# Optimization experiments

Hardware: AMD Instinct MI355X
Metric: run time of the kernel (lower is better)

Reference implementation:

```python
"""Two-layer hybrid decoder trunk (interleaved + parallel head groups).

Layer 0 (even): RMSNorm -> one combined input projection partitioned into
  gated linear attention (GLA, chunked) heads and forgetting-attention (FoX) heads
  -> concat -> one output projection -> residual; RMSNorm -> SwiGLU -> residual.
Layer 1 (odd): RMSNorm -> one combined input projection partitioned into
  Griffin RG-LRU channel blocks (short conv + real-gated recurrence, GeLU gate branch)
  and stick-breaking attention heads -> concat -> one output projection -> residual;
  RMSNorm -> SwiGLU -> residual.
Final RMSNorm.
Input x: (BATCH, SEQ, D_MODEL) float32. Output: (BATCH, SEQ, D_MODEL).
No positional encoding anywhere: order enters only through causal decays / recurrence.
"""
import jax, jax.numpy as jnp
from jax import lax
import numpy as np

D_MODEL = 4096
BATCH = 4
SEQ = 2048
DEPTH = 2

MIX_WIDTH = D_MODEL
EPS = 1e-6
Q_BLOCK = 128
GLA_HEADS = 4
GLA_DK = D_MODEL // 16
GLA_DV = D_MODEL // 8
GLA_QK = GLA_HEADS * GLA_DK
GLA_V = GLA_HEADS * GLA_DV
GLA_GATE_RANK = 16
GLA_GATE_TAU = 16.0
GLA_CHUNK = 64
FOX_HEAD_DIM = 128
FOX_W = MIX_WIDTH // 2
FOX_HEADS = FOX_W // FOX_HEAD_DIM
RG_WIDTH = MIX_WIDTH // 2
RG_BLOCK = 256
RG_BLOCKS = RG_WIDTH // RG_BLOCK
RG_CONV = 4
RG_C = 8.0
SB_HEAD_DIM = 128
SB_W = MIX_WIDTH // 2
SB_HEADS = SB_W // SB_HEAD_DIM
D_FF = -(-8 * D_MODEL // (3 * 256)) * 256
N_EVEN = (DEPTH + 1) // 2
N_ODD = DEPTH // 2
AB_SIZES = (GLA_QK, GLA_QK, GLA_V, GLA_V, GLA_GATE_RANK, FOX_W, FOX_W, FOX_W, FOX_HEADS)
CD_SIZES = (RG_WIDTH, RG_WIDTH, SB_W, SB_W, SB_W)
AB_IN = sum(AB_SIZES)
CD_IN = sum(CD_SIZES)
AB_OUT = GLA_V + FOX_W
CD_OUT = RG_WIDTH + SB_W


def rmsnorm(x, g):
    xf = x.astype(jnp.float32)
    y = xf * lax.rsqrt(jnp.mean(xf * xf, axis=-1, keepdims=True) + EPS)
    return (y * g.astype(jnp.float32)).astype(x.dtype)


def split_cols(t, sizes):
    idx = [int(v) for v in np.cumsum(sizes)[:-1]]
    return jnp.split(t, idx, axis=-1)


def gla_chunked(q, k, v, log_a):
    B, S, H, K = q.shape
    V = v.shape[-1]
    n = S // GLA_CHUNK

    def to_chunks(t):
        return t.reshape(B, n, GLA_CHUNK, H, t.shape[-1]).transpose(1, 0, 3, 2, 4).astype(jnp.float32)

    qc, kc, vc, ac = to_chunks(q), to_chunks(k), to_chunks(v), to_chunks(log_a)
    bc = jnp.cumsum(ac, axis=-2)
    causal = jnp.tril(jnp.ones((GLA_CHUNK, GLA_CHUNK), bool))

    def step(state, inp):
        qi, ki, vi, bi = inp
        inter = jnp.einsum('bhtk,bhkv->bhtv', qi * jnp.exp(bi), state)
        diff = bi[:, :, :, None, :] - bi[:, :, None, :, :]
        decay = jnp.exp(jnp.where(causal[:, :, None], diff, -jnp.inf))
        scores = jnp.einsum('bhtk,bhsk,bhtsk->bhts', qi, ki, decay)
        intra = jnp.einsum('bhts,bhsv->bhtv', scores, vi)
        b_last = bi[:, :, -1:, :]
        k_dec = ki * jnp.exp(b_last - bi)
        state = jnp.exp(b_last[:, :, 0, :])[..., None] * state + jnp.einsum('bhsk,bhsv->bhkv', k_dec, vi)
        return state, inter + intra

    state0 = jnp.zeros((B, H, K, V), jnp.float32)
    _, out = lax.scan(step, state0, (qc, kc, vc, bc))
    return out.transpose(1, 0, 3, 2, 4).reshape(B, S, H, V)


def forgetting_attention(q, k, v, log_f):
    B, S, H, Dh = q.shape
    n = S // Q_BLOCK
    c = jnp.cumsum(log_f.astype(jnp.float32), axis=1).transpose(0, 2, 1)
    qb = q.reshape(B, n, Q_BLOCK, H, Dh).transpose(1, 0, 2, 3, 4)
    cb = c.reshape(B, H, n, Q_BLOCK).transpose(2, 0, 1, 3)
    pos_k = jnp.arange(S)
    scale = Dh ** -0.5

    def block(args):
        qi, ci, i = args
        pos_q = i * Q_BLOCK + jnp.arange(Q_BLOCK)
        logits = (jnp.einsum('bqhd,bkhd->bhqk', qi, k).astype(jnp.float32) * scale
                  + ci[:, :, :, None] - c[:, :, None, :])
        logits = jnp.where(pos_k[None, :] <= pos_q[:, None], logits, -jnp.inf)
        p = jax.nn.softmax(logits, axis=-1)
        return jnp.einsum('bhqk,bkhd->bqhd', p.astype(v.dtype), v)

    out = lax.map(block, (qb, cb, jnp.arange(n)))
    return out.transpose(1, 0, 2, 3, 4).reshape(B, S, H, Dh)


def stick_breaking_attention(q, k, v):
    B, S, H, Dh = q.shape
    n = S // Q_BLOCK
    qb = q.reshape(B, n, Q_BLOCK, H, Dh).transpose(1, 0, 2, 3, 4)
    pos_k = jnp.arange(S)
    scale = Dh ** -0.5

    def block(args):
        qi, i = args
        pos_q = i * Q_BLOCK + jnp.arange(Q_BLOCK)
        mask = (pos_k[None, :] < pos_q[:, None])[None, None]
        z = jnp.einsum('bqhd,bkhd->bhqk', qi, k).astype(jnp.float32) * scale
        log_beta = jax.nn.log_sigmoid(z)
        log_1m = jnp.where(mask, jax.nn.log_sigmoid(-z), 0.0)
        suffix = lax.cumsum(log_1m, axis=3, reverse=True) - log_1m
        a = jnp.where(mask, jnp.exp(log_beta + suffix), 0.0)
        return jnp.einsum('bhqk,bkhd->bqhd', a.astype(v.dtype), v)

    out = lax.map(block, (qb, jnp.arange(n)))
    return out.transpose(1, 0, 2, 3, 4).reshape(B, S, H, Dh)


def rg_lru_branch(xb, conv_w, conv_b, w_x, b_x, w_a, b_a, lam):
    B, S, W = xb.shape
    xc = lax.conv_general_dilated(xb, conv_w[:, None, :].astype(xb.dtype), window_strides=(1,),
                                  padding=[(RG_CONV - 1, 0)], dimension_numbers=('NWC', 'WIO', 'NWC'),
                                  feature_group_count=W) + conv_b
    xg = xc.reshape(B, S, RG_BLOCKS, RG_BLOCK)
    gate_x = jax.nn.sigmoid(jnp.einsum('bsgi,gij->bsgj', xg, w_x).reshape(B, S, W) + b_x)
    gate_a = jax.nn.sigmoid(jnp.einsum('bsgi,gij->bsgj', xg, w_a).reshape(B, S, W) + b_a)
    log_a = -RG_C * gate_a.astype(jnp.float32) * jax.nn.softplus(-lam.astype(jnp.float32))
    a = jnp.exp(log_a)
    u = jnp.sqrt(-jnp.expm1(2.0 * log_a)) * (gate_x * xc).astype(jnp.float32)

    def combine(left, right):
        a_l, b_l = left
        a_r, b_r = right
        return a_l * a_r, a_r * b_l + b_r

    _, h = lax.associative_scan(combine, (a, u), axis=1)
    return h.astype(xb.dtype)


def even_mixer(u, w_in, gla_w_gate_up, gla_b_gate, gla_norm, fox_b_f, w_out):
    B, S, _ = u.shape
    proj = u @ w_in
    gq, gk, gv, gg, glr, fq, fk, fv, ff = split_cols(proj, AB_SIZES)
    gq = gq.reshape(B, S, GLA_HEADS, GLA_DK) * (GLA_DK ** -0.5)
    gk = gk.reshape(B, S, GLA_HEADS, GLA_DK)
    gv = gv.reshape(B, S, GLA_HEADS, GLA_DV)
    log_alpha = jax.nn.log_sigmoid((glr @ gla_w_gate_up + gla_b_gate).astype(jnp.float32)) / GLA_GATE_TAU
    log_alpha = log_alpha.reshape(B, S, GLA_HEADS, GLA_DK)
    o_gla = gla_chunked(gq, gk, gv, log_alpha).astype(u.dtype)
    o_gla = rmsnorm(o_gla, gla_norm) * jax.nn.silu(gg.reshape(B, S, GLA_HEADS, GLA_DV))
    o_gla = o_gla.reshape(B, S, GLA_V)
    fq = fq.reshape(B, S, FOX_HEADS, FOX_HEAD_DIM)
    fk = fk.reshape(B, S, FOX_HEADS, FOX_HEAD_DIM)
    fv = fv.reshape(B, S, FOX_HEADS, FOX_HEAD_DIM)
    log_f = jax.nn.log_sigmoid((ff + fox_b_f).astype(jnp.float32))
    o_fox = forgetting_attention(fq, fk, fv, log_f).reshape(B, S, FOX_W)
    return jnp.concatenate([o_gla, o_fox], axis=-1) @ w_out


def odd_mixer(u, w_in, conv_w, conv_b, w_x, b_x, w_a, b_a, lam, w_out):
    B, S, _ = u.shape
    proj = u @ w_in
    ry, rx, sq, sk, sv = split_cols(proj, CD_SIZES)
    o_rg = rg_lru_branch(rx, conv_w, conv_b, w_x, b_x, w_a, b_a, lam) * jax.nn.gelu(ry)
    sq = sq.reshape(B, S, SB_HEADS, SB_HEAD_DIM)
    sk = sk.reshape(B, S, SB_HEADS, SB_HEAD_DIM)
    sv = sv.reshape(B, S, SB_HEADS, SB_HEAD_DIM)
    o_sb = stick_breaking_attention(sq, sk, sv).reshape(B, S, SB_W)
    return jnp.concatenate([o_rg, o_sb], axis=-1) @ w_out


def swiglu(u, w_gate, w_up, w_down):
    return (jax.nn.silu(u @ w_gate) * (u @ w_up)) @ w_down


def setup_inputs(seed: int = 0) -> dict:
    key = jax.random.key(seed)
    ks = jax.random.split(key, 24)
    f32 = jnp.float32

    def nrm(k, shape, fan_in):
        return jax.random.normal(k, shape, f32) * (fan_in ** -0.5)

    def gain(k, shape):
        return 1.0 + 0.02 * jax.random.normal(k, shape, f32)

    def small(k, shape):
        return 0.01 * jax.random.normal(k, shape, f32)

    u = jax.random.uniform(ks[21], (N_ODD, RG_WIDTH), f32, minval=0.9, maxval=0.999)
    p = u ** (1.0 / RG_C)
    rg_lambda = jnp.log(p) - jnp.log1p(-p)
    return {
        'x': jax.random.normal(ks[0], (BATCH, SEQ, D_MODEL), f32),
        'norm_mix': gain(ks[1], (DEPTH, D_MODEL)),
        'norm_ffn': gain(ks[2], (DEPTH, D_MODEL)),
        'ffn_w_gate': nrm(ks[3], (DEPTH, D_MODEL, D_FF), D_MODEL),
        'ffn_w_up': nrm(ks[4], (DEPTH, D_MODEL, D_FF), D_MODEL),
        'ffn_w_down': nrm(ks[5], (DEPTH, D_FF, D_MODEL), D_FF),
        'ab_w_in': nrm(ks[6], (N_EVEN, D_MODEL, AB_IN), D_MODEL),
        'gla_w_gate_up': nrm(ks[7], (N_EVEN, GLA_GATE_RANK, GLA_QK), GLA_GATE_RANK),
        'gla_b_gate': small(ks[8], (N_EVEN, GLA_QK)),
        'gla_norm': gain(ks[9], (N_EVEN, GLA_DV)),
        'fox_b_f': 3.0 + 0.5 * jax.random.normal(ks[10], (N_EVEN, FOX_HEADS), f32),
        'ab_w_out': nrm(ks[11], (N_EVEN, AB_OUT, D_MODEL), AB_OUT),
        'cd_w_in': nrm(ks[12], (N_ODD, D_MODEL, CD_IN), D_MODEL),
        'rg_conv_w': nrm(ks[13], (N_ODD, RG_CONV, RG_WIDTH), RG_CONV),
        'rg_conv_b': small(ks[14], (N_ODD, RG_WIDTH)),
        'rg_w_x': nrm(ks[15], (N_ODD, RG_BLOCKS, RG_BLOCK, RG_BLOCK), RG_BLOCK),
        'rg_b_x': small(ks[16], (N_ODD, RG_WIDTH)),
        'rg_w_a': nrm(ks[17], (N_ODD, RG_BLOCKS, RG_BLOCK, RG_BLOCK), RG_BLOCK),
        'rg_b_a': small(ks[18], (N_ODD, RG_WIDTH)),
        'rg_lambda': rg_lambda,
        'cd_w_out': nrm(ks[19], (N_ODD, CD_OUT, D_MODEL), CD_OUT),
        'final_norm': gain(ks[20], (D_MODEL,)),
    }


def reference(x, norm_mix, norm_ffn, ffn_w_gate, ffn_w_up, ffn_w_down, ab_w_in, gla_w_gate_up,
              gla_b_gate, gla_norm, fox_b_f, ab_w_out, cd_w_in, rg_conv_w, rg_conv_b, rg_w_x,
              rg_b_x, rg_w_a, rg_b_a, rg_lambda, cd_w_out, final_norm):
    h = x
    for layer in range(DEPTH):
        i = layer // 2
        u = rmsnorm(h, norm_mix[layer])
        if layer % 2 == 0:
            h = h + even_mixer(u, ab_w_in[i], gla_w_gate_up[i], gla_b_gate[i], gla_norm[i],
                               fox_b_f[i], ab_w_out[i])
        else:
            h = h + odd_mixer(u, cd_w_in[i], rg_conv_w[i], rg_conv_b[i], rg_w_x[i], rg_b_x[i],
                              rg_w_a[i], rg_b_a[i], rg_lambda[i], cd_w_out[i])
        u = rmsnorm(h, norm_ffn[layer])
        h = h + swiglu(u, ffn_w_gate[layer], ffn_w_up[layer], ffn_w_down[layer])
    return rmsnorm(h, final_norm)
```

## Files before the change

### kernel.hip

```cpp
#include <hip/hip_runtime.h>
#include <cstdio>
#include <cstdint>

#define LAS __attribute__((address_space(3)))
#define GAS __attribute__((address_space(1)))
typedef unsigned short bf16_t;
typedef short bf16x8 __attribute__((ext_vector_type(8)));
typedef short s16x4 __attribute__((ext_vector_type(4)));
typedef float f32x4 __attribute__((ext_vector_type(4)));
typedef float f32x2 __attribute__((ext_vector_type(2)));
typedef float f32x16 __attribute__((ext_vector_type(16)));
typedef unsigned u32x4 __attribute__((ext_vector_type(4)));
typedef unsigned u32x2 __attribute__((ext_vector_type(2)));

constexpr int DM = 4096, NB = 4, SEQ = 2048, MTOK = NB * SEQ;
constexpr int DFF = 11008;
constexpr int AB_MAIN = 12288;
constexpr int AB_IN = 12320, CD_IN = 10240;
constexpr int PJ_GQ = 0, PJ_GK = 1024, PJ_GV = 2048, PJ_GG = 4096, PJ_FQ = 6144, PJ_FK = 8192, PJ_FV = 10240;
constexpr int PJ_RY = 0, PJ_RX = 2048, PJ_SQ = 4096, PJ_SK = 6144, PJ_SV = 8192;
constexpr float EPS = 1e-6f;

__device__ __forceinline__ unsigned cvt_pk_bf16(float lo, float hi) { unsigned r; asm volatile("v_cvt_pk_bf16_f32 %0, %1, %2" : "=v"(r) : "v"(lo), "v"(hi)); return r; }
__device__ __forceinline__ float bf2f(bf16_t v) { return __uint_as_float(((unsigned)v) << 16); }
__device__ __forceinline__ float bflo(unsigned w) { return __uint_as_float(w << 16); }
__device__ __forceinline__ float bfhi(unsigned w) { return __uint_as_float(w & 0xffff0000u); }
__device__ __forceinline__ bf16_t f2bf(float f) { return (bf16_t)(cvt_pk_bf16(f, 0.f) & 0xffffu); }
__device__ __forceinline__ int crow(int r, int hi) { return (r & 3) + 8 * (r >> 2) + 4 * hi; }
__device__ __forceinline__ bf16x8 pack8(float a0, float a1, float a2, float a3, float a4, float a5, float a6, float a7) {
    u32x4 w = {cvt_pk_bf16(a0, a1), cvt_pk_bf16(a2, a3), cvt_pk_bf16(a4, a5), cvt_pk_bf16(a6, a7)}; return __builtin_bit_cast(bf16x8, w); }
__device__ __forceinline__ float wave_sum(float v) {
#pragma unroll
    for (int o = 1; o < 64; o <<= 1) v += __shfl_xor(v, o);
    return v; }
__device__ __forceinline__ float log_sigmoid_acc(float x) { return fminf(x, 0.f) - log1pf(expf(-fabsf(x))); }
#define LDS_WAIT() asm volatile("s_waitcnt lgkmcnt(0)" ::: "memory")
#define VM_WAIT() asm volatile("s_waitcnt vmcnt(0)" ::: "memory")
#define MFMA32(a, b, c) __builtin_amdgcn_mfma_f32_32x32x16_bf16((a), (b), (c), 0, 0, 0)
typedef LAS const char* lds_cptr;
__device__ __forceinline__ s16x4 vtr(lds_cptr p) { return __builtin_bit_cast(s16x4, __builtin_amdgcn_ds_read_tr16_b64_v4i16((LAS s16x4*)p)); }
__device__ __forceinline__ bf16x8 cat4(s16x4 lo, s16x4 hi) { bf16x8 r; r[0] = lo[0]; r[1] = lo[1]; r[2] = lo[2]; r[3] = lo[3]; r[4] = hi[0]; r[5] = hi[1]; r[6] = hi[2]; r[7] = hi[3]; return r; }

namespace pg8 {
#define PG8_LAS __attribute__((address_space(3)))
typedef unsigned short bf16_t;
typedef short bf16x8 __attribute__((ext_vector_type(8)));
typedef float f32x4 __attribute__((ext_vector_type(4)));
typedef unsigned u32x4 __attribute__((ext_vector_type(4)));
constexpr int BM = 256, BK = 64, HALF = 128, HTB = HALF * BK * 2  , STAGE_BYTES = 8 * HTB, NXCD = 8, WGM = 8;

__host__ __device__ __forceinline__ int lds_byte(int r, int c) { const int st = (r >> 4) * 2 + (c >> 5), rr = r & 15, cc = c & 31, ob = rr * 64 + cc * 2; return st * 1024 + (ob ^ (((ob >> 9) & 1) << 5)); }
__host__ __device__ __forceinline__ void stage_rc(int b, int& R, int& C) { const int st = b / 1024, sb = b % 1024, swz = sb ^ (((sb >> 9) & 1) << 5); R = (st >> 1) * 16 + swz / 64; C = (st & 1) * 32 + (swz % 64) / 2; }
__host__ __device__ __forceinline__ int perm32(int rho) { const int n = rho >> 4, i = rho & 15; return 8 * (i >> 2) + 4 * n + (i & 3); }

struct Unit { int pm, pn; };
struct Gemm { const bf16_t* A; const bf16_t* Bt; int M, N, K; };

struct StaticOrder {
    int nM, nN, nwg, G, c;
    __host__ __device__ void init(int M, int N, int G_, int c_) { nM = M / BM; nN = N / BM; nwg = nM * nN; G = G_; c = c_; }
    __host__ __device__ bool next(int i, Unit& u) const {
        const long L = (long)i * G + c; if (L >= nwg) return false;
        int wgid = (int)L; { const int q = nwg / NXCD, r = nwg % NXCD, xcd = wgid % NXCD, off = wgid / NXCD; wgid = (xcd < r ? xcd * (q + 1) : r * (q + 1) + (xcd - r) * q) + off; }
        const int nig = WGM * nN, gid = wgid / nig, fm = gid * WGM, gsz = (nM - fm) < WGM ? (nM - fm) : WGM;
        u.pm = fm + ((wgid % nig) % gsz); u.pn = (wgid % nig) / gsz; return true;
    }
    __device__ __forceinline__ void a_ready(const Unit&) const {}
    __device__ __forceinline__ void done(const Unit&) const {}
};
__device__ __forceinline__ unsigned cvt_pk_bf16(float lo, float hi) { unsigned r; asm volatile("v_cvt_pk_bf16_f32 %0, %1, %2" : "=v"(r) : "v"(lo), "v"(hi)); return r; }
constexpr float RMS_EPS = 1e-6f, RMS_INV_D = 1.0f / 4096.0f;

template <bool SCALE> struct EpiBf16 {
    static constexpr bool PERM = true, AFTER_DRAIN = false;
    bf16_t* O; int ldc; const float* ssq;
    __device__ __forceinline__ void operator()(const f32x4 (&acc)[2][2][4][2], const Unit& u, int wr, int wc, int fr, int fq) const {
        const int row0 = u.pm * BM + wr * 64 + fr, col0 = u.pn * BM + wc * 32 + 8 * fq;
#pragma unroll
        for (int ai = 0; ai < 2; ++ai)
#pragma unroll
            for (int m = 0; m < 4; ++m) { const int row = row0 + ai * HALF + m * 16; bf16_t* rowp = O + (size_t)row * ldc + col0;
                float rs = 1.0f; if (SCALE) rs = __builtin_amdgcn_rsqf(ssq[row] * RMS_INV_D + RMS_EPS);
#pragma unroll
                for (int bj = 0; bj < 2; ++bj) { const f32x4 v0 = acc[ai][bj][m][0] * rs, v1 = acc[ai][bj][m][1] * rs;
                    u32x4 w; w.x = cvt_pk_bf16(v0[0], v0[1]); w.y = cvt_pk_bf16(v0[2], v0[3]); w.z = cvt_pk_bf16(v1[0], v1[1]); w.w = cvt_pk_bf16(v1[2], v1[3]);
                    *(u32x4*)(rowp + bj * HALF) = w; } }
    }
};
struct EpiRes {
    static constexpr bool PERM = false, AFTER_DRAIN = false;
    const float* base; float* out; int ldc; bf16_t* hb; float* ssq;
    __device__ __forceinline__ void operator()(const f32x4 (&acc)[2][2][4][2], const Unit& u, int wr, int wc, int fr, int fq) const {
        const int row0 = u.pm * BM + wr * 64 + fr, col0 = u.pn * BM + wc * 32 + 4 * fq;
#pragma unroll
        for (int ai = 0; ai < 2; ++ai)
#pragma unroll
            for (int m = 0; m < 4; ++m) { const int row = row0 + ai * HALF + m * 16; const size_t off = (size_t)row * ldc + col0; float q = 0.f;
#pragma unroll
                for (int bj = 0; bj < 2; ++bj)
#pragma unroll
                    for (int n = 0; n < 2; ++n) { const f32x4 bs = *(const f32x4*)(base + off + bj * HALF + n * 16); const f32x4 v = bs + acc[ai][bj][m][n]; *(f32x4*)(out + off + bj * HALF + n * 16) = v;
                        q += (v[0] * v[0] + v[1] * v[1]) + (v[2] * v[2] + v[3] * v[3]);
                        if (hb) { u32x2 w; w.x = cvt_pk_bf16(v[0], v[1]); w.y = cvt_pk_bf16(v[2], v[3]); *(u32x2*)(hb + off + bj * HALF + n * 16) = w; } }
                q += __shfl_xor(q, 16); q += __shfl_xor(q, 32);
                if (fq == 0) atomicAdd(ssq + row, q);
                asm volatile("" ::: "memory"); }
    }
};
struct EpiSwiGLU {
    static constexpr bool PERM = true, AFTER_DRAIN = false;
    bf16_t* O; int ldc; const float* ssq;
    __device__ __forceinline__ void operator()(const f32x4 (&acc)[2][2][4][2], const Unit& u, int wr, int wc, int fr, int fq) const {
        const int row0 = u.pm * BM + wr * 64 + fr, col0 = u.pn * HALF + wc * 32 + 8 * fq;
#pragma unroll
        for (int ai = 0; ai < 2; ++ai)
#pragma unroll
            for (int m = 0; m < 4; ++m) { const int row = row0 + ai * HALF + m * 16; bf16_t* rowp = O + (size_t)row * ldc + col0; float a[8];
                const float rs = __builtin_amdgcn_rsqf(ssq[row] * RMS_INV_D + RMS_EPS);
#pragma unroll
                for (int n = 0; n < 2; ++n)
#pragma unroll
                    for (int i = 0; i < 4; ++i) { const float g = acc[ai][0][m][n][i] * rs, up = acc[ai][1][m][n][i] * rs; a[4 * n + i] = g * up * __builtin_amdgcn_rcpf(1.0f + __expf(-g)); }
                u32x4 w; w.x = cvt_pk_bf16(a[0], a[1]); w.y = cvt_pk_bf16(a[2], a[3]); w.z = cvt_pk_bf16(a[4], a[5]); w.w = cvt_pk_bf16(a[6], a[7]);
                *(u32x4*)rowp = w; }
    }
};

template <class Epi, class Sched, bool ALIGN_EPI = false, bool SP2 = false>
__device__ __forceinline__ void gemm_phase(PG8_LAS unsigned char* lds, const Gemm g, const Sched& S, const Epi& E) {
    const int tid = threadIdx.x, wid = __builtin_amdgcn_readfirstlane(tid >> 6), lane = tid & 63, wr = wid >> 2, wc = wid & 3, fr = lane & 15, fq = lane >> 4;
    const int K = g.K, nt = K / BK;
    unsigned voffA[2], voffB[2];
#pragma unroll
    for (int i = 0; i < 2; ++i) { int R, C; stage_rc(tid * 16 + i * 8192, R, C); const int Rb = Epi::PERM ? ((R & ~31) + perm32(R & 31)) : R;
        voffA[i] = (unsigned)(R * K + C) * 2u; voffB[i] = (unsigned)(Rb * K + C) * 2u; }
    const size_t kstep = (size_t)(BK * 2);
    const size_t hstep = (size_t)HALF * K * 2;
    const size_t tstep = 2 * hstep;
    const unsigned ldsw = (unsigned)wid * 1024u;
    const int aoff = lds_byte(wr * 64 + fr, fq * 8), boff = lds_byte(wc * 32 + fr, fq * 8);
#define PG8_SA(b, h) (((b) * 2 + (h)) * HTB)
#define PG8_SB(b, h) ((4 + (b) * 2 + (h)) * HTB)
#define PG8_STAGE(bufoff, gbase, voff) do { _Pragma("unroll") for (int _i = 0; _i < 2; ++_i) \
        __builtin_amdgcn_global_load_lds((const unsigned*)((const char*)(gbase) + (voff)[_i]), (PG8_LAS unsigned*)(lds + (bufoff) + ldsw + _i * 8192), 16, 0, 0); } while (0)
#define PG8_LDA(dst, b, h) do { _Pragma("unroll") for (int m = 0; m < 4; ++m) _Pragma("unroll") for (int k = 0; k < 2; ++k) dst[m][k] = *(const PG8_LAS bf16x8*)(lds + PG8_SA(b, h) + aoff + m * 2048 + k * 1024); } while (0)
#define PG8_LDB(dst, b, h) do { _Pragma("unroll") for (int n = 0; n < 2; ++n) _Pragma("unroll") for (int k = 0; k < 2; ++k) dst[n][k] = *(const PG8_LAS bf16x8*)(lds + PG8_SB(b, h) + boff + n * 2048 + k * 1024); } while (0)
#define PG8_MMA(ai, bj, At, Bt) do { __builtin_amdgcn_s_setprio(1); _Pragma("unroll") for (int m = 0; m < 4; ++m) _Pragma("unroll") for (int n = 0; n < 2; ++n) _Pragma("unroll") for (int k = 0; k < 2; ++k) \
        acc[ai][bj][m][n] = __builtin_amdgcn_mfma_f32_16x16x32_bf16(Bt[n][k], At[m][k], acc[ai][bj][m][n], 0, 0, 0); __builtin_amdgcn_s_setprio(0); } while (0)
#define PG8_WAIT_V(n) asm volatile("s_waitcnt vmcnt(" #n ")" ::: "memory")
#define PG8_WAIT_L(n) asm volatile("s_waitcnt lgkmcnt(" #n ")" ::: "memory")
#define PG8_BAR __builtin_amdgcn_s_barrier()
#define PG8_SCHED __builtin_amdgcn_sched_barrier(0)
    Unit cur, nxt; int ui = 0;
    if (!S.next(0, cur)) return;
    f32x4 acc[2][2][4][2];
#pragma unroll
    for (int a = 0; a < 2; ++a)
#pragma unroll
        for (int b = 0; b < 2; ++b)
#pragma unroll
            for (int m = 0; m < 4; ++m)
#pragma unroll
                for (int n = 0; n < 2; ++n) acc[a][b][m][n] = (f32x4){0.f, 0.f, 0.f, 0.f};
    bf16x8 At[4][2], B0[2][2], B1[2][2];
    const char* cA = (const char*)g.A + (size_t)cur.pm * tstep; const char* cB = (const char*)g.Bt + (size_t)cur.pn * tstep;
    S.a_ready(cur);
    if constexpr (SP2) {
        PG8_STAGE(PG8_SB(0, 0), cB, voffB); PG8_STAGE(PG8_SB(0, 1), cB + hstep, voffB); PG8_STAGE(PG8_SA(0, 0), cA, voffA); PG8_STAGE(PG8_SA(0, 1), cA + hstep, voffA);
        if (wr == 1) PG8_BAR;
        PG8_WAIT_V(2); PG8_BAR;
        PG8_STAGE(PG8_SB(1, 0), cB + kstep, voffB); PG8_STAGE(PG8_SA(1, 0), cA + kstep, voffA); PG8_STAGE(PG8_SB(1, 1), cB + hstep + kstep, voffB);
// ... 148 lines not shown
constexpr size_t WS_SMALL32 = 1208 * MiB, WS_CF = 1209 * MiB, WS_QT = 1210 * MiB, WS_KDT = 1226 * MiB, WS_PM = 1242 * MiB, WS_GDEC = 1246 * MiB, WS_ORAW = 1247 * MiB, WS_SSQ = 1311 * MiB;
constexpr size_t WS_END = 1313 * MiB;
constexpr int CW_BAR = 4096, CW_SSQ = 131072;

constexpr int RING_BYTES = 131072;
constexpr int LDSCTL_OFF = RING_BYTES, MISC_OFF = LDSCTL_OFF + 320;
constexpr int LDS_BYTES = 147456;
constexpr int NWAVES = 8, NTHR = 512;

struct Params {
    const float *x, *norm_mix, *norm_ffn, *ffn_w_gate, *ffn_w_up, *ffn_w_down, *ab_w_in, *gla_w_gate_up, *gla_b_gate, *gla_norm, *fox_b_f, *ab_w_out,
                *cd_w_in, *rg_conv_w, *rg_conv_b, *rg_w_x, *rg_b_x, *rg_w_a, *rg_b_a, *rg_lambda, *cd_w_out, *final_norm;
    float* out; unsigned char* ws; int ph_lo, ph_hi;
};

__device__ __forceinline__ void tr_item(const float* W, int ldn, int K, int n_src0, bf16_t* WT, int row_dst0, LAS float* scr, int kb, int lane, const float* gain = nullptr) {
    const int k0 = 64 * kb, c = lane & 7;
    f32x4 g0 = {1.f, 1.f, 1.f, 1.f}, g1 = {1.f, 1.f, 1.f, 1.f};
    if (gain) { g0 = *(const f32x4*)(gain + k0 + 8 * c); g1 = *(const f32x4*)(gain + k0 + 8 * c + 4); }
#pragma unroll 8
    for (int i = 0; i < 32; ++i) { const int kk = 2 * i + (lane >> 5); scr[kk * 33 + (lane & 31)] = W[(size_t)(k0 + kk) * ldn + n_src0 + (lane & 31)]; }
    LDS_WAIT(); asm volatile("" ::: "memory");
#pragma unroll
    for (int j = 0; j < 4; ++j) { const int n = (lane >> 3) + 8 * j; const LAS float* s = scr + (8 * c) * 33 + n;
        u32x4 o; o.x = cvt_pk_bf16(s[0 * 33] * g0.x, s[1 * 33] * g0.y); o.y = cvt_pk_bf16(s[2 * 33] * g0.z, s[3 * 33] * g0.w); o.z = cvt_pk_bf16(s[4 * 33] * g1.x, s[5 * 33] * g1.y); o.w = cvt_pk_bf16(s[6 * 33] * g1.z, s[7 * 33] * g1.w);
        *(u32x4*)(WT + (size_t)(row_dst0 + n) * K + k0 + 8 * c) = o; }
    LDS_WAIT(); asm volatile("" ::: "memory");
}
#define TR_JOB(W_, ldn_, K_, nsrc0_, ncols_, WT_, rdst0_, gain_) { constexpr int nnb_ = (ncols_) / 32, nit_ = ((K_) / 64) * nnb_; \
    if (r < nit_) { const int kb_ = r / nnb_, nb_ = r % nnb_; tr_item((W_), (ldn_), (K_), (nsrc0_) + 32 * nb_, (WT_), (rdst0_) + 32 * nb_, scr, kb_, lane, (gain_)); continue; } r -= nit_; }
#define TR_JOB_GU(W_, WT_, off_, gain_) { constexpr int nnb_ = DFF / 32, nit_ = (DM / 64) * nnb_; \
    if (r < nit_) { const int kb_ = r / nnb_, nb_ = r % nnb_, c0_ = 32 * nb_; tr_item((W_), DFF, DM, c0_, (WT_), 256 * (c0_ / 128) + (c0_ % 128) + (off_), scr, kb_, lane, (gain_)); continue; } r -= nit_; }

__device__ __forceinline__ void rms_row_bf16(const float* xrow, const float* g, bf16_t* orow, int lane) {
    const f32x4* xr = (const f32x4*)xrow + lane; const f32x4* gr = (const f32x4*)g + lane;
    f32x4 v[16]; float s = 0.f;
#pragma unroll
    for (int j = 0; j < 16; ++j) { v[j] = xr[64 * j]; s += (v[j].x * v[j].x + v[j].y * v[j].y) + (v[j].z * v[j].z + v[j].w * v[j].w); }
    const float rstd = 1.0f / sqrtf(wave_sum(s) * (1.0f / DM) + EPS);
    u32x2* o8 = (u32x2*)orow + lane;
#pragma unroll
    for (int j = 0; j < 16; ++j) { const f32x4 gg = gr[64 * j]; u32x2 w; w.x = cvt_pk_bf16(v[j].x * rstd * gg.x, v[j].y * rstd * gg.y); w.y = cvt_pk_bf16(v[j].z * rstd * gg.z, v[j].w * rstd * gg.w); o8[64 * j] = w; }
}
__device__ __forceinline__ void rms_row_f32(const float* xrow, const float* g, float* orow, int lane) {
    const f32x4* xr = (const f32x4*)xrow + lane; const f32x4* gr = (const f32x4*)g + lane;
    f32x4 v[16]; float s = 0.f;
#pragma unroll
    for (int j = 0; j < 16; ++j) { v[j] = xr[64 * j]; s += (v[j].x * v[j].x + v[j].y * v[j].y) + (v[j].z * v[j].z + v[j].w * v[j].w); }
    const float rstd = 1.0f / sqrtf(wave_sum(s) * (1.0f / DM) + EPS);
    f32x4* o = (f32x4*)orow + lane;
#pragma unroll
    for (int j = 0; j < 16; ++j) { const f32x4 gg = gr[64 * j]; o[64 * j] = v[j] * rstd * gg; }
}
__device__ __forceinline__ void phase_final_norm(const float* H, const float* ssq, const float* g, float* out, int gw, int ngw, int lane) {
    const f32x4* gr = (const f32x4*)g + lane;
    for (int m = gw; m < MTOK; m += ngw) { const float rstd = 1.0f / sqrtf(ssq[m] * (1.0f / DM) + EPS);
        const f32x4* xr = (const f32x4*)(H + (size_t)m * DM) + lane; f32x4* o = (f32x4*)(out + (size_t)m * DM) + lane;
#pragma unroll
        for (int j = 0; j < 16; ++j) o[64 * j] = xr[64 * j] * rstd * gr[64 * j]; }
}
__device__ __forceinline__ void phase_rms_bf16(const float* src, const float* g, bf16_t* dst, int gw, int ngw, int lane) {
    for (int m = gw; m < MTOK; m += ngw) rms_row_bf16(src + (size_t)m * DM, g, dst + (size_t)m * DM, lane);
}

__device__ __forceinline__ void phase_p0(const Params& p, LAS unsigned char* lds, int gw, int ngw, int wave, int lane) {
    unsigned char* ws = p.ws;
    LAS float* scr = (LAS float*)(lds + wave * 8704);
    bf16_t* WAB_IN = (bf16_t*)(ws + WS_WAB_IN); bf16_t* WAB_OUT = (bf16_t*)(ws + WS_WAB_OUT); bf16_t* WGU0 = (bf16_t*)(ws + WS_WGU0); bf16_t* WDN0 = (bf16_t*)(ws + WS_WDN0);
    bf16_t* WCD_IN = (bf16_t*)(ws + WS_WCD_IN); bf16_t* WCD_OUT = (bf16_t*)(ws + WS_WCD_OUT); bf16_t* WGU1 = (bf16_t*)(ws + WS_WGU1); bf16_t* WDN1 = (bf16_t*)(ws + WS_WDN1);
    bf16_t* WRG = (bf16_t*)(ws + WS_WRG);
    constexpr int I_AB = (DM / 64) * (6144 / 32), I_SQ = (DM / 64) * (DM / 32), I_CD = (DM / 64) * (CD_IN / 32), I_GU = (DM / 64) * (DFF / 32), I_DN = (DFF / 64) * (DM / 32), I_RG = 16 * (256 / 64) * (256 / 32);
    constexpr int NITEMS = 2 * I_AB + 2 * I_SQ + I_CD + 4 * I_GU + 2 * I_DN + I_RG;
    for (int it = gw; it < NITEMS; it += ngw) {
        int r = it;
        TR_JOB(p.ab_w_in, AB_IN, DM, 0, 6144, WAB_IN, 0, nullptr)
        TR_JOB(p.ab_w_in, AB_IN, DM, 6160, 6144, WAB_IN, 6144, nullptr)
        TR_JOB(p.ab_w_out, DM, DM, 0, DM, WAB_OUT, 0, nullptr)
        TR_JOB_GU(p.ffn_w_gate, WGU0, 0, p.norm_ffn)
        TR_JOB_GU(p.ffn_w_up, WGU0, 128, p.norm_ffn)
        TR_JOB(p.ffn_w_down, DM, DFF, 0, DM, WDN0, 0, nullptr)
        TR_JOB(p.cd_w_in, CD_IN, DM, 0, CD_IN, WCD_IN, 0, p.norm_mix + DM)
        TR_JOB(p.cd_w_out, DM, DM, 0, DM, WCD_OUT, 0, nullptr)
        TR_JOB_GU(p.ffn_w_gate + (size_t)DM * DFF, WGU1, 0, p.norm_ffn + DM)
        TR_JOB_GU(p.ffn_w_up + (size_t)DM * DFF, WGU1, 128, p.norm_ffn + DM)
        TR_JOB(p.ffn_w_down + (size_t)DFF * DM, DM, DFF, 0, DM, WDN1, 0, nullptr)
        {
            const int mat = r / 32, rr = r % 32, kb_ = rr / 8, nb_ = rr % 8;
            const float* W = (mat < 8 ? p.rg_w_x : p.rg_w_a) + (size_t)(mat & 7) * 65536;
            tr_item(W, 256, 256, 32 * nb_, WRG + (size_t)mat * 65536, 32 * nb_, scr, kb_, lane);
        }
    }
    { bf16_t* WS_ = (bf16_t*)(ws + WS_WSMALL);
      for (int i = gw * 64 + lane; i < 32 * DM; i += ngw * 64) { const int c = i & 31, k = i >> 5; const int sc = c < 16 ? 6144 + c : 12304 + (c - 16);
          WS_[(size_t)c * DM + k] = f2bf(p.ab_w_in[(size_t)k * AB_IN + sc]); } }
    phase_rms_bf16(p.x, p.norm_mix, (bf16_t*)(ws + WS_U), gw, ngw, lane);
}

__device__ __forceinline__ void phase_small32(const Params& p, LAS unsigned char* lds, int wave, int lane) {
    const bf16_t* U = (const bf16_t*)(p.ws + WS_U); const bf16_t* WS_ = (const bf16_t*)(p.ws + WS_WSMALL); float* S32 = (float*)(p.ws + WS_SMALL32);
    LAS float* red = (LAS float*)lds;
    const int h = lane >> 5, c = lane & 31;
    for (int unit = blockIdx.x; unit < MTOK / 32; unit += gridDim.x) {
        const int row0 = unit * 32, kbase = wave * 512;
        f32x16 acc; for (int i = 0; i < 16; ++i) acc[i] = 0.f;
        const bf16_t* ap = U + (size_t)(row0 + c) * DM + kbase + 8 * h; const bf16_t* bp = WS_ + (size_t)c * DM + kbase + 8 * h;
#pragma unroll 8
        for (int s = 0; s < 32; ++s) { const bf16x8 a = *(const bf16x8*)(ap + 16 * s), b = *(const bf16x8*)(bp + 16 * s); acc = MFMA32(a, b, acc); }
#pragma unroll
        for (int r = 0; r < 16; ++r) red[(wave * 32 + crow(r, h)) * 33 + c] = acc[r];
        __syncthreads();
        for (int i = threadIdx.x; i < 1024; i += NTHR) { const int t = i >> 5, cc = i & 31; float s = 0.f;
#pragma unroll
// ... 375 lines not shown
#pragma unroll 16
                for (int t = 0; t < 128; ++t) { hstate = GA[t * 32 + lane] * hstate + GX[t * 32 + lane]; HB[t * 32 + lane] = hstate; } }
            __syncthreads();
            { const float ry[8] = {bflo(ryraw.x), bfhi(ryraw.x), bflo(ryraw.y), bfhi(ryraw.y), bflo(ryraw.z), bfhi(ryraw.z), bflo(ryraw.w), bfhi(ryraw.w)};
              const f32x4 h0 = *(const LAS f32x4*)(HB + et * 32 + ej), h1 = *(const LAS f32x4*)(HB + et * 32 + ej + 4);
              u32x4 o; o.x = cvt_pk_bf16(h0.x * gelu_tanh(ry[0]), h0.y * gelu_tanh(ry[1])); o.y = cvt_pk_bf16(h0.z * gelu_tanh(ry[2]), h0.w * gelu_tanh(ry[3]));
              o.z = cvt_pk_bf16(h1.x * gelu_tanh(ry[4]), h1.y * gelu_tanh(ry[5])); o.w = cvt_pk_bf16(h1.z * gelu_tanh(ry[6]), h1.w * gelu_tanh(ry[7]));
              *(u32x4*)(O + (R0 + et) * DM + c0 + ej) = o; }
        }
        __syncthreads();
    }
}

#ifndef REP_P0
#define REP_P0 1
#endif
#ifndef REP_GEMM
#define REP_GEMM 1
#endif
#ifndef REP_MIX0
#define REP_MIX0 1
#endif
#ifndef REP_MIX1
#define REP_MIX1 1
#endif
#ifndef REP_RMS
#define REP_RMS 1
#endif
#ifndef MK_N_LAUNCHES
#define MK_N_LAUNCHES 1
#endif
constexpr int N_PHASES = 16;
struct Args { Params p; int li, pad; };

__device__ __forceinline__ void attn_phase_fox(const Params& p, LAS unsigned char* lds, int wave, int lane) {
    const bf16_t* PROJ = (const bf16_t*)(p.ws + WS_PROJ);
    const AttnIO io{PROJ + PJ_FQ, PROJ + PJ_FK, PROJ + PJ_FV, AB_MAIN, (bf16_t*)(p.ws + WS_O) + 2048, DM};
    const float* CF = (const float*)(p.ws + WS_CF);
    for (int pr = blockIdx.x; pr < 256; pr += gridDim.x) { const int b = pr >> 6, hd = (pr >> 2) & 15, x = pr & 3;
        fox_unit(io, CF, lds, b, hd, 7 - x, wave, lane);
        fox_unit(io, CF, lds, b, hd, x, wave, lane); }
}
__device__ __forceinline__ void attn_phase_sb(const Params& p, LAS unsigned char* lds, int wave, int lane) {
    const bf16_t* PROJ = (const bf16_t*)(p.ws + WS_PROJ);
    const AttnIO io{PROJ + PJ_SQ, PROJ + PJ_SK, PROJ + PJ_SV, CD_IN, (bf16_t*)(p.ws + WS_O) + 2048, DM};
    for (int pr = blockIdx.x; pr < 256; pr += gridDim.x) { const int b = pr >> 6, hd = (pr >> 2) & 15, x = pr & 3;
        sb_unit(io, lds, b, hd, 7 - x, wave, lane);
        sb_unit(io, lds, b, hd, x, wave, lane); }
}

template <int layer>
__device__ __forceinline__ void layer_phases(const Params& p, LAS unsigned char* lds, const XcdBarrier& bar, int lo, int hi, int G, int gw, int ngw, int wave, int lane) {
    unsigned char* ws = p.ws;
    bf16_t* U = (bf16_t*)(ws + WS_U); bf16_t* PROJ = (bf16_t*)(ws + WS_PROJ); bf16_t* O = (bf16_t*)(ws + WS_O); float* H = (float*)(ws + WS_H); bf16_t* ACT = (bf16_t*)(ws + WS_ACT); float* SSQ = (float*)(ws + WS_CTL) + CW_SSQ;
#define IN(k) (lo <= (k) && (k) < hi)
#define SEAM(k) do { if ((k) + 1 < hi) xcd_barrier(bar); } while (0)
        constexpr int kb = 1 + 7 * layer;
        if (IN(kb)) {
            if (layer == 0) {
                pg8::Gemm g{U, (const bf16_t*)(ws + WS_WAB_IN), MTOK, AB_MAIN, DM}; pg8::StaticOrder S; S.init(MTOK, AB_MAIN, G, (int)blockIdx.x);
                pg8::EpiBf16<false> E{PROJ, AB_MAIN, nullptr};
                for (int rep = 0; rep < REP_GEMM; ++rep) { pg8::gemm_phase<pg8::EpiBf16<false>, pg8::StaticOrder, true, true>(lds, g, S, E); __syncthreads(); }
                phase_small32(p, lds, wave, lane);
            } else {
                pg8::Gemm g{U, (const bf16_t*)(ws + WS_WCD_IN), MTOK, CD_IN, DM}; pg8::StaticOrder S; S.init(MTOK, CD_IN, G, (int)blockIdx.x);
                pg8::EpiBf16<true> E{PROJ, CD_IN, SSQ + 1 * MTOK};
                for (int rep = 0; rep < REP_GEMM; ++rep) { pg8::gemm_phase<pg8::EpiBf16<true>, pg8::StaticOrder, true, true>(lds, g, S, E); __syncthreads(); }
            }
            SEAM(kb);
        }
        if (layer == 0 && IN(kb + 1)) { for (int rep = 0; rep < (REP_MIX0 == 5 ? 2 : 1); ++rep) { phase_fox_cumsum(p, gw, ngw, lane); phase_gla_pre(p, lds, wave, lane); } SEAM(kb + 1); }
        if (IN(kb + 2)) {
            if (layer == 0) { phase_gla_seq(p, lds, wave, lane); __syncthreads(); attn_phase_fox(p, lds, wave, lane); __syncthreads();
#if REP_MIX0 == 3
 attn_phase_fox(p, lds, wave, lane); __syncthreads();
#endif
#if REP_MIX0 == 4
 phase_gla_seq(p, lds, wave, lane); __syncthreads();
#endif
 }
            else { phase_rg(p, lds, wave, lane); __syncthreads(); attn_phase_sb(p, lds, wave, lane); __syncthreads();
#if REP_MIX1 == 2
 phase_rg(p, lds, wave, lane); __syncthreads(); attn_phase_sb(p, lds, wave, lane); __syncthreads();
#endif
#if REP_MIX1 == 3
 phase_rg(p, lds, wave, lane); __syncthreads();
#endif
 }
            SEAM(kb + 2);
        }
        if (layer == 0 && IN(kb + 3)) { for (int rep = 0; rep < (REP_MIX0 == 6 ? 2 : 1); ++rep) phase_gla_post(p, gw, ngw, lane); SEAM(kb + 3); }
        if (IN(kb + 4)) {
            pg8::Gemm g{O, (const bf16_t*)(ws + (layer ? WS_WCD_OUT : WS_WAB_OUT)), MTOK, DM, DM}; pg8::StaticOrder S; S.init(MTOK, DM, G, (int)blockIdx.x);
            pg8::EpiRes E{layer ? (const float*)H : p.x, H, DM, U, SSQ + (2 * layer) * MTOK};
            pg8::gemm_phase<pg8::EpiRes, pg8::StaticOrder, true, true>(lds, g, S, E);
            SEAM(kb + 4);
        }
        if (IN(kb + 5)) {
            pg8::Gemm g{U, (const bf16_t*)(ws + (layer ? WS_WGU1 : WS_WGU0)), MTOK, 2 * DFF, DM}; pg8::StaticOrder S; S.init(MTOK, 2 * DFF, G, (int)blockIdx.x);
            pg8::EpiSwiGLU E{ACT, DFF, SSQ + (2 * layer) * MTOK};
            for (int rep = 0; rep < REP_GEMM; ++rep) { pg8::gemm_phase<pg8::EpiSwiGLU, pg8::StaticOrder, true, true>(lds, g, S, E); __syncthreads(); }
            SEAM(kb + 5);
        }
        if (IN(kb + 6)) {
            pg8::Gemm g{ACT, (const bf16_t*)(ws + (layer ? WS_WDN1 : WS_WDN0)), MTOK, DM, DFF}; pg8::StaticOrder S; S.init(MTOK, DM, G, (int)blockIdx.x);
            pg8::EpiRes E{H, H, DM, layer ? (bf16_t*)nullptr : U, SSQ + (2 * layer + 1) * MTOK};
            pg8::gemm_phase<pg8::EpiRes, pg8::StaticOrder, true, true>(lds, g, S, E);
            SEAM(kb + 6);
        }
#undef IN
#undef SEAM
}

__global__ void __launch_bounds__(NTHR, 2) hybrid_fwd(Args args) {
    extern __shared__ __attribute__((aligned(16))) unsigned char lds_raw[];
    LAS unsigned char* lds = (LAS unsigned char*)lds_raw;
    const Params& p = args.p;
    const int tid = threadIdx.x, lane = tid & 63, wave = __builtin_amdgcn_readfirstlane(tid >> 6);
    const int G = gridDim.x, gw = blockIdx.x * NWAVES + wave, ngw = G * NWAVES;
    for (int u = tid; u < (LDS_BYTES - LDSCTL_OFF) / 4; u += NTHR) ((LAS unsigned*)(lds + LDSCTL_OFF))[u] = 0u;
    __syncthreads();
    unsigned* ctl = (unsigned*)(p.ws + WS_CTL);
    XcdBarrier bar = xcd_barrier_post(ctl + CW_BAR + args.li * XCD_BAR_WORDS, (volatile LAS unsigned*)(lds + MISC_OFF) + 8);
    const int lo = p.ph_lo, hi = p.ph_hi;
#define IN(k) (lo <= (k) && (k) < hi)
#define SEAM(k) do { if ((k) + 1 < hi) xcd_barrier(bar); } while (0)
    if (IN(0)) { for (int rep = 0; rep < REP_P0; ++rep) { phase_p0(p, lds, gw, ngw, wave, lane); __syncthreads(); } SEAM(0); }

    layer_phases<0>(p, lds, bar, lo, hi, G, gw, ngw, wave, lane);
    layer_phases<1>(p, lds, bar, lo, hi, G, gw, ngw, wave, lane);
    if (IN(15)) phase_final_norm((const float*)(p.ws + WS_H), (const float*)(p.ws + WS_CTL) + CW_SSQ + 3 * MTOK, p.final_norm, p.out, gw, ngw, lane);
#undef IN
#undef SEAM
}

extern "C" void kernel_launch(void* const* d_in, const int* in_sizes, int n_in, void* d_out, int out_size, void* d_ws, size_t ws_size, hipStream_t stream) {
    static int grid = 0;
    if (grid == 0) {
        if (n_in != 22 || in_sizes[0] != MTOK * DM || out_size != MTOK * DM || ws_size < WS_END) {
            fprintf(stderr, "kernel_launch: unexpected problem (n_in %d, in0 %d, out %d, ws %zu, need %zu); nothing launched\n", n_in, n_in > 0 ? in_sizes[0] : -1, out_size, ws_size, (size_t)WS_END); grid = -1; return; }
        int dev = 0, cus = 0, per_cu = 0;
        if (hipGetDevice(&dev) != hipSuccess || hipDeviceGetAttribute(&cus, hipDeviceAttributeMultiprocessorCount, dev) != hipSuccess) { fprintf(stderr, "kernel_launch: device query failed\n"); grid = -1; return; }
        if (hipFuncSetAttribute((const void*)hybrid_fwd, hipFuncAttributeMaxDynamicSharedMemorySize, LDS_BYTES) != hipSuccess) { fprintf(stderr, "kernel_launch: hipFuncSetAttribute failed\n"); grid = -1; return; }
        if (hipOccupancyMaxActiveBlocksPerMultiprocessor(&per_cu, (const void*)hybrid_fwd, NTHR, LDS_BYTES) != hipSuccess || per_cu < 1) {
            fprintf(stderr, "kernel_launch: occupancy query reports %d workgroups per CU; nothing launched\n", per_cu); (void)hipGetLastError(); grid = -1; return; }
        grid = cus;
    }
    if (grid < 0) return;
    if (hipMemsetAsync((char*)d_ws + WS_CTL, 0, CTL_ZERO_BYTES, stream) != hipSuccess) { fprintf(stderr, "kernel_launch: memset failed\n"); return; }
    Args a{};
    const float** pp = (const float**)&a.p;
    for (int i = 0; i < 22; ++i) pp[i] = (const float*)d_in[i];
    a.p.out = (float*)d_out; a.p.ws = (unsigned char*)d_ws;
#if MK_N_LAUNCHES == 1
    a.p.ph_lo = 0; a.p.ph_hi = N_PHASES; a.li = 0; a.pad = 0;
    hipLaunchKernelGGL(hybrid_fwd, dim3(grid), dim3(NTHR), LDS_BYTES, stream, a);
    { const hipError_t le = hipPeekAtLastError(); if (le != hipSuccess) fprintf(stderr, "kernel_launch: launch failed: %s\n", hipGetErrorName(le)); }
#else
    for (int k = 0; k < N_PHASES; ++k) { a.p.ph_lo = k; a.p.ph_hi = k + 1; a.li = k; a.pad = 0;
        hipLaunchKernelGGL(hybrid_fwd, dim3(grid), dim3(NTHR), LDS_BYTES, stream, a);
        const hipError_t le = hipPeekAtLastError(); if (le != hipSuccess) { fprintf(stderr, "kernel_launch: launch %d failed: %s\n", k, hipGetErrorName(le)); break; } }
#endif
}
```

Before: 6.354 ms.

## Keep residual stream in bf16 and accumulate row sum-of-squares as fixed-point integers

The fp32 residual buffer is dropped. Residual epilogues now read the previous residual as bf16 (or fp32 x for the first layer), add the GEMM result, and write only a bf16 copy. The final norm reads this bf16 stream. Row sum-of-squares are accumulated with 64-bit fixed-point integer atomics instead of float atomics. The aim is to cut the fp32 residual read/write traffic and the duplicate bf16 store, at the cost of bf16 rounding of the residual across layers and a larger SSQ control area.

```diff
diff --git a/kernel.hip b/kernel.hip
--- a/kernel.hip
+++ b/kernel.hip
@@ -69,54 +69,59 @@
     __device__ __forceinline__ void done(const Unit&) const {}
 };
 __device__ __forceinline__ unsigned cvt_pk_bf16(float lo, float hi) { unsigned r; asm volatile("v_cvt_pk_bf16_f32 %0, %1, %2" : "=v"(r) : "v"(lo), "v"(hi)); return r; }
-constexpr float RMS_EPS = 1e-6f, RMS_INV_D = 1.0f / 4096.0f;
+constexpr float RMS_EPS = 1e-6f, RMS_INV_D = 1.0f / 4096.0f, SSQ_FIX = 16777216.0f, SSQ_UNFIX = 1.0f / 16777216.0f;
+typedef unsigned long long ssq_t;
+__device__ __forceinline__ float ssq_rstd(const ssq_t* ssq, int row) { return __builtin_amdgcn_rsqf((float)ssq[row] * (SSQ_UNFIX * RMS_INV_D) + RMS_EPS); }
 
 template <bool SCALE> struct EpiBf16 {
     static constexpr bool PERM = true, AFTER_DRAIN = false;
-    bf16_t* O; int ldc; const float* ssq;
+    bf16_t* O; int ldc; const ssq_t* ssq;
     __device__ __forceinline__ void operator()(const f32x4 (&acc)[2][2][4][2], const Unit& u, int wr, int wc, int fr, int fq) const {
         const int row0 = u.pm * BM + wr * 64 + fr, col0 = u.pn * BM + wc * 32 + 8 * fq;
 #pragma unroll
         for (int ai = 0; ai < 2; ++ai)
 #pragma unroll
             for (int m = 0; m < 4; ++m) { const int row = row0 + ai * HALF + m * 16; bf16_t* rowp = O + (size_t)row * ldc + col0;
-                float rs = 1.0f; if (SCALE) rs = __builtin_amdgcn_rsqf(ssq[row] * RMS_INV_D + RMS_EPS);
+                float rs = 1.0f; if (SCALE) rs = ssq_rstd(ssq, row);
 #pragma unroll
                 for (int bj = 0; bj < 2; ++bj) { const f32x4 v0 = acc[ai][bj][m][0] * rs, v1 = acc[ai][bj][m][1] * rs;
                     u32x4 w; w.x = cvt_pk_bf16(v0[0], v0[1]); w.y = cvt_pk_bf16(v0[2], v0[3]); w.z = cvt_pk_bf16(v1[0], v1[1]); w.w = cvt_pk_bf16(v1[2], v1[3]);
                     *(u32x4*)(rowp + bj * HALF) = w; } }
     }
 };
-struct EpiRes {
-    static constexpr bool PERM = false, AFTER_DRAIN = false;
-    const float* base; float* out; int ldc; bf16_t* hb; float* ssq;
+template <bool BASE_F32> struct EpiRes {
+    static constexpr bool PERM = true, AFTER_DRAIN = false;
+    const void* base; bf16_t* out; int ldc; ssq_t* ssq;
     __device__ __forceinline__ void operator()(const f32x4 (&acc)[2][2][4][2], const Unit& u, int wr, int wc, int fr, int fq) const {
-        const int row0 = u.pm * BM + wr * 64 + fr, col0 = u.pn * BM + wc * 32 + 4 * fq;
+        const int row0 = u.pm * BM + wr * 64 + fr, col0 = u.pn * BM + wc * 32 + 8 * fq;
 #pragma unroll
         for (int ai = 0; ai < 2; ++ai)
 #pragma unroll
             for (int m = 0; m < 4; ++m) { const int row = row0 + ai * HALF + m * 16; const size_t off = (size_t)row * ldc + col0; float q = 0.f;
 #pragma unroll
-                for (int bj = 0; bj < 2; ++bj)
-#pragma unroll
-                    for (int n = 0; n < 2; ++n) { const f32x4 bs = *(const f32x4*)(base + off + bj * HALF + n * 16); const f32x4 v = bs + acc[ai][bj][m][n]; *(f32x4*)(out + off + bj * HALF + n * 16) = v;
-                        q += (v[0] * v[0] + v[1] * v[1]) + (v[2] * v[2] + v[3] * v[3]);
-                        if (hb) { u32x2 w; w.x = cvt_pk_bf16(v[0], v[1]); w.y = cvt_pk_bf16(v[2], v[3]); *(u32x2*)(hb + off + bj * HALF + n * 16) = w; } }
+                for (int bj = 0; bj < 2; ++bj) { f32x4 v0 = acc[ai][bj][m][0], v1 = acc[ai][bj][m][1];
+                    if (BASE_F32) { const float* bp = (const float*)base + off + bj * HALF; v0 += *(const f32x4*)bp; v1 += *(const f32x4*)(bp + 4); }
+                    else { const u32x4 r = *(const u32x4*)((const bf16_t*)base + off + bj * HALF);
+                        v0 += (f32x4){__uint_as_float(r.x << 16), __uint_as_float(r.x & 0xffff0000u), __uint_as_float(r.y << 16), __uint_as_float(r.y & 0xffff0000u)};
+                        v1 += (f32x4){__uint_as_float(r.z << 16), __uint_as_float(r.z & 0xffff0000u), __uint_as_float(r.w << 16), __uint_as_float(r.w & 0xffff0000u)}; }
+                    q += ((v0[0] * v0[0] + v0[1] * v0[1]) + (v0[2] * v0[2] + v0[3] * v0[3])) + ((v1[0] * v1[0] + v1[1] * v1[1]) + (v1[2] * v1[2] + v1[3] * v1[3]));
+                    u32x4 w; w.x = cvt_pk_bf16(v0[0], v0[1]); w.y = cvt_pk_bf16(v0[2], v0[3]); w.z = cvt_pk_bf16(v1[0], v1[1]); w.w = cvt_pk_bf16(v1[2], v1[3]);
+                    *(u32x4*)(out + off + bj * HALF) = w; }
                 q += __shfl_xor(q, 16); q += __shfl_xor(q, 32);
-                if (fq == 0) atomicAdd(ssq + row, q);
+                if (fq == 0) atomicAdd(ssq + row, (ssq_t)(q * SSQ_FIX + 0.5f));
                 asm volatile("" ::: "memory"); }
     }
 };
 struct EpiSwiGLU {
     static constexpr bool PERM = true, AFTER_DRAIN = false;
-    bf16_t* O; int ldc; const float* ssq;
+    bf16_t* O; int ldc; const ssq_t* ssq;
     __device__ __forceinline__ void operator()(const f32x4 (&acc)[2][2][4][2], const Unit& u, int wr, int wc, int fr, int fq) const {
         const int row0 = u.pm * BM + wr * 64 + fr, col0 = u.pn * HALF + wc * 32 + 8 * fq;
 #pragma unroll
         for (int ai = 0; ai < 2; ++ai)
 #pragma unroll
             for (int m = 0; m < 4; ++m) { const int row = row0 + ai * HALF + m * 16; bf16_t* rowp = O + (size_t)row * ldc + col0; float a[8];
-                const float rs = __builtin_amdgcn_rsqf(ssq[row] * RMS_INV_D + RMS_EPS);
+                const float rs = ssq_rstd(ssq, row);
 #pragma unroll
                 for (int n = 0; n < 2; ++n)
 #pragma unroll
@@ -371,12 +376,14 @@
 #pragma unroll
     for (int j = 0; j < 16; ++j) { const f32x4 gg = gr[64 * j]; o[64 * j] = v[j] * rstd * gg; }
 }
-__device__ __forceinline__ void phase_final_norm(const float* H, const float* ssq, const float* g, float* out, int gw, int ngw, int lane) {
-    const f32x4* gr = (const f32x4*)g + lane;
-    for (int m = gw; m < MTOK; m += ngw) { const float rstd = 1.0f / sqrtf(ssq[m] * (1.0f / DM) + EPS);
-        const f32x4* xr = (const f32x4*)(H + (size_t)m * DM) + lane; f32x4* o = (f32x4*)(out + (size_t)m * DM) + lane;
-#pragma unroll
-        for (int j = 0; j < 16; ++j) o[64 * j] = xr[64 * j] * rstd * gr[64 * j]; }
+__device__ __forceinline__ void phase_final_norm(const bf16_t* Hb, const unsigned long long* ssq, const float* g, float* out, int gw, int ngw, int lane) {
+    for (int m = gw; m < MTOK; m += ngw) { const float rstd = 1.0f / sqrtf((float)ssq[m] * (1.0f / 16777216.0f) * (1.0f / DM) + EPS);
+        const u32x4* xr = (const u32x4*)(Hb + (size_t)m * DM) + lane; f32x4* o = (f32x4*)(out + (size_t)m * DM); const f32x4* gr = (const f32x4*)g;
+#pragma unroll
+        for (int j = 0; j < 8; ++j) { const u32x4 r = xr[64 * j]; const int c4 = 2 * (64 * j + lane);
+            const f32x4 g0 = gr[c4], g1 = gr[c4 + 1];
+            o[c4] = (f32x4){bflo(r.x) * rstd * g0.x, bfhi(r.x) * rstd * g0.y, bflo(r.y) * rstd * g0.z, bfhi(r.y) * rstd * g0.w};
+            o[c4 + 1] = (f32x4){bflo(r.z) * rstd * g1.x, bfhi(r.z) * rstd * g1.y, bflo(r.w) * rstd * g1.z, bfhi(r.w) * rstd * g1.w}; } }
 }
 __device__ __forceinline__ void phase_rms_bf16(const float* src, const float* g, bf16_t* dst, int gw, int ngw, int lane) {
     for (int m = gw; m < MTOK; m += ngw) rms_row_bf16(src + (size_t)m * DM, g, dst + (size_t)m * DM, lane);
@@ -858,7 +865,7 @@
 template <int layer>
 __device__ __forceinline__ void layer_phases(const Params& p, LAS unsigned char* lds, const XcdBarrier& bar, int lo, int hi, int G, int gw, int ngw, int wave, int lane) {
     unsigned char* ws = p.ws;
-    bf16_t* U = (bf16_t*)(ws + WS_U); bf16_t* PROJ = (bf16_t*)(ws + WS_PROJ); bf16_t* O = (bf16_t*)(ws + WS_O); float* H = (float*)(ws + WS_H); bf16_t* ACT = (bf16_t*)(ws + WS_ACT); float* SSQ = (float*)(ws + WS_CTL) + CW_SSQ;
+    bf16_t* U = (bf16_t*)(ws + WS_U); bf16_t* PROJ = (bf16_t*)(ws + WS_PROJ); bf16_t* O = (bf16_t*)(ws + WS_O); bf16_t* ACT = (bf16_t*)(ws + WS_ACT); pg8::ssq_t* SSQ = (pg8::ssq_t*)((unsigned*)(ws + WS_CTL) + CW_SSQ);
 #define IN(k) (lo <= (k) && (k) < hi)
 #define SEAM(k) do { if ((k) + 1 < hi) xcd_barrier(bar); } while (0)
         constexpr int kb = 1 + 7 * layer;
@@ -898,8 +905,8 @@
         if (layer == 0 && IN(kb + 3)) { for (int rep = 0; rep < (REP_MIX0 == 6 ? 2 : 1); ++rep) phase_gla_post(p, gw, ngw, lane); SEAM(kb + 3); }
         if (IN(kb + 4)) {
             pg8::Gemm g{O, (const bf16_t*)(ws + (layer ? WS_WCD_OUT : WS_WAB_OUT)), MTOK, DM, DM}; pg8::StaticOrder S; S.init(MTOK, DM, G, (int)blockIdx.x);
-            pg8::EpiRes E{layer ? (const float*)H : p.x, H, DM, U, SSQ + (2 * layer) * MTOK};
-            pg8::gemm_phase<pg8::EpiRes, pg8::StaticOrder, true, true>(lds, g, S, E);
+            if (layer == 0) { pg8::EpiRes<true> E{p.x, U, DM, SSQ + (2 * layer) * MTOK}; pg8::gemm_phase<pg8::EpiRes<true>, pg8::StaticOrder, true, true>(lds, g, S, E); }
+            else { pg8::EpiRes<false> E{U, U, DM, SSQ + (2 * layer) * MTOK}; pg8::gemm_phase<pg8::EpiRes<false>, pg8::StaticOrder, true, true>(lds, g, S, E); }
             SEAM(kb + 4);
         }
         if (IN(kb + 5)) {
@@ -910,8 +917,8 @@
         }
         if (IN(kb + 6)) {
             pg8::Gemm g{ACT, (const bf16_t*)(ws + (layer ? WS_WDN1 : WS_WDN0)), MTOK, DM, DFF}; pg8::StaticOrder S; S.init(MTOK, DM, G, (int)blockIdx.x);
-            pg8::EpiRes E{H, H, DM, layer ? (bf16_t*)nullptr : U, SSQ + (2 * layer + 1) * MTOK};
-            pg8::gemm_phase<pg8::EpiRes, pg8::StaticOrder, true, true>(lds, g, S, E);
+            pg8::EpiRes<false> E{U, U, DM, SSQ + (2 * layer + 1) * MTOK};
+            pg8::gemm_phase<pg8::EpiRes<false>, pg8::StaticOrder, true, true>(lds, g, S, E);
             SEAM(kb + 6);
         }
 #undef IN
@@ -935,7 +942,7 @@
 
     layer_phases<0>(p, lds, bar, lo, hi, G, gw, ngw, wave, lane);
     layer_phases<1>(p, lds, bar, lo, hi, G, gw, ngw, wave, lane);
-    if (IN(15)) phase_final_norm((const float*)(p.ws + WS_H), (const float*)(p.ws + WS_CTL) + CW_SSQ + 3 * MTOK, p.final_norm, p.out, gw, ngw, lane);
+    if (IN(15)) phase_final_norm((const bf16_t*)(p.ws + WS_U), (const unsigned long long*)((const unsigned*)(p.ws + WS_CTL) + CW_SSQ) + 3 * MTOK, p.final_norm, p.out, gw, ngw, lane);
 #undef IN
 #undef SEAM
 }
```

Result: faster. 6.199 ms (-2.4%).
